# Performance work log

Hardware: AMD Instinct MI355X
Metric: run time of the kernel (lower is better)

Reference implementation:

```python
"""One inference step of a 2-layer hybrid decoder trunk (RetNet retention / Hawk RG-LRU interleaved,
macaron half-step SwiGLU FFNs, DeepNorm post-LayerNorm), run for a prompt group and a sample group
that share all weights.

Inputs:
  x_prompt   (BATCH, SEQ, D_MODEL)        new sequences, positions 0..SEQ-1
  x_sample   (DEC_BATCH, DEC_SEQ, D_MODEL) new tokens at positions PAST_LEN..PAST_LEN+DEC_SEQ-1
  state_ret  (N_RET_LAYERS, DEC_BATCH, RET_HEADS, RET_DK, RET_DV)  retention recurrent state
  state_conv (N_REC_LAYERS, DEC_BATCH, CONV_W-1, D_RNN)            last conv-input rows
  state_lru  (N_REC_LAYERS, DEC_BATCH, D_RNN)                      RG-LRU hidden state
  weights (see setup_inputs)
Output tuple:
  (y_prompt (BATCH, SEQ, D_MODEL),
   y_sample (DEC_BATCH, DEC_SEQ, D_MODEL),
   new_ret_prompt  (N_RET_LAYERS, BATCH, RET_HEADS, RET_DK, RET_DV),
   new_conv_prompt (N_REC_LAYERS, BATCH, CONV_W-1, D_RNN),
   new_lru_prompt  (N_REC_LAYERS, BATCH, D_RNN),
   new_ret_sample  (N_RET_LAYERS, DEC_BATCH, RET_HEADS, RET_DK, RET_DV),
   new_conv_sample (N_REC_LAYERS, DEC_BATCH, CONV_W-1, D_RNN),
   new_lru_sample  (N_REC_LAYERS, DEC_BATCH, D_RNN))
"""
import math
import jax, jax.numpy as jnp
from jax import lax

D_MODEL = 1024
BATCH = 8
SEQ = 2048
DEPTH = 2
DEC_BATCH = 128
DEC_SEQ = 4
PAST_LEN = 16384

N_MIXERS = 2
N_RET_LAYERS = (DEPTH + 1) // 2
N_REC_LAYERS = DEPTH // 2
RET_HEADS = 4
RET_DK = D_MODEL // RET_HEADS
RET_DV = 2 * D_MODEL // RET_HEADS
RET_QK = RET_HEADS * RET_DK
RET_VDIM = RET_HEADS * RET_DV
RET_CHUNK = 128
ROPE_BASE = 10000.0
D_RNN = 1280
LRU_BLOCKS = 8
LRU_BS = D_RNN // LRU_BLOCKS
CONV_W = 4
LRU_C = 8.0
D_FF = 2816
ALPHA = (2.0 * DEPTH) ** 0.25
BETA = (8.0 * DEPTH) ** -0.25
LN_EPS = 1e-5
GN_EPS = 1e-6


def layer_norm(x, g, b):
    xf = x.astype(jnp.float32)
    mu = jnp.mean(xf, -1, keepdims=True)
    var = jnp.mean(jnp.square(xf - mu), -1, keepdims=True)
    return ((xf - mu) * lax.rsqrt(var + LN_EPS) * g + b).astype(x.dtype)


def swiglu(x, w_in, w_out):
    g, u = jnp.split(x @ w_in, 2, axis=-1)
    return (jax.nn.silu(g) * u) @ w_out


def rotary(x, pos):
    half = x.shape[-1] // 2
    inv = ROPE_BASE ** (-jnp.arange(half, dtype=jnp.float32) / half)
    ang = pos.astype(jnp.float32)[:, None] * inv[None, :]
    cos, sin = jnp.cos(ang), jnp.sin(ang)
    x1, x2 = x[..., :half], x[..., half:]
    return jnp.concatenate([x1 * cos - x2 * sin, x1 * sin + x2 * cos], axis=-1)


def retention_log_gamma():
    return jnp.log1p(-jnp.exp2(-5.0 - jnp.arange(RET_HEADS, dtype=jnp.float32)))


def retention_chunkwise(q, k, v, s0):
    B, H, T, dk = q.shape
    dv = v.shape[-1]
    C = math.gcd(T, RET_CHUNK)
    n = T // C
    lg = retention_log_gamma()
    idx = jnp.arange(C, dtype=jnp.float32)
    rel = idx[:, None] - idx[None, :]
    dmask = jnp.where(rel >= 0, jnp.exp(lg[:, None, None] * jnp.maximum(rel, 0.0)), 0.0)
    q_dec = jnp.exp(lg[:, None] * (idx + 1.0))[:, :, None]
    k_dec = jnp.exp(lg[:, None] * (C - 1.0 - idx))[:, :, None]
    chunk_dec = jnp.exp(lg * C)[:, None, None]

    def to_chunks(a):
        return a.reshape(B, H, n, C, a.shape[-1]).transpose(2, 0, 1, 3, 4)

    def step(s, qkv):
        qc, kc, vc = qkv
        scores = jnp.einsum('bhcd,bhed->bhce', qc, kc) * dmask
        o = (jnp.einsum('bhce,bhev->bhcv', scores, vc)
             + jnp.einsum('bhcd,bhdv->bhcv', qc * q_dec, s))
        s = s * chunk_dec + jnp.einsum('bhcd,bhcv->bhdv', kc * k_dec, vc)
        return s, o

    s, o = lax.scan(step, s0, (to_chunks(q), to_chunks(k), to_chunks(v)))
    o = o.transpose(1, 2, 0, 3, 4).reshape(B, H, T, dv)
    return o, s


def retention_mixer(x, pos, s0, w_in, gn_g, w_out):
    B, T, _ = x.shape
    proj = x @ w_in
    q, k, v, g = jnp.split(proj, [RET_QK, 2 * RET_QK, 2 * RET_QK + RET_VDIM], axis=-1)

    def heads(a, d):
        return a.reshape(B, T, RET_HEADS, d).transpose(0, 2, 1, 3).astype(jnp.float32)

    q = rotary(heads(q, RET_DK), pos)
    k = rotary(heads(k, RET_DK), pos) * (RET_DK ** -0.5)
    v = heads(v, RET_DV)
    o, s = retention_chunkwise(q, k, v, s0.astype(jnp.float32))
    mu = jnp.mean(o, -1, keepdims=True)
    var = jnp.mean(jnp.square(o - mu), -1, keepdims=True)
    o = ((o - mu) * lax.rsqrt(var + GN_EPS)).transpose(0, 2, 1, 3).reshape(B, T, RET_VDIM) * gn_g
    y = (jax.nn.silu(g.astype(jnp.float32)) * o).astype(x.dtype) @ w_out
    return y, s


def rglru_mixer(x, conv_buf, h0, w_in, conv_w, conv_b, w_a, b_a, w_i, b_i, lam, w_out):
    B, T, _ = x.shape
    gate_br, xb = jnp.split(x @ w_in, 2, axis=-1)
    gate_br = jax.nn.gelu(gate_br, approximate=True)
    xp = jnp.concatenate([conv_buf.astype(xb.dtype), xb], axis=1)
    xc = conv_b + sum(conv_w[j] * xp[:, j:j + T] for j in range(CONV_W))
    new_buf = xp[:, T:]
    xcb = xc.reshape(B, T, LRU_BLOCKS, LRU_BS)
    r = jax.nn.sigmoid(jnp.einsum('btni,nij->btnj', xcb, w_a).reshape(B, T, D_RNN) + b_a)
    i = jax.nn.sigmoid(jnp.einsum('btni,nij->btnj', xcb, w_i).reshape(B, T, D_RNN) + b_i)
    log_a = -LRU_C * r.astype(jnp.float32) * jax.nn.softplus(-lam.astype(jnp.float32))
    a = jnp.exp(log_a)
    u = jnp.sqrt(-jnp.expm1(2.0 * log_a)) * (i * xc).astype(jnp.float32)

    def step(h, au):
        a_t, u_t = au
        h = a_t * h + u_t
        return h, h

    h_last, hs = lax.scan(step, h0.astype(jnp.float32), (a.transpose(1, 0, 2), u.transpose(1, 0, 2)))
    hs = hs.transpose(1, 0, 2).astype(x.dtype)
    y = (gate_br * hs) @ w_out
    return y, new_buf, h_last


def trunk(x, pos, ret_states, conv_states, lru_states, ln_g, ln_b, ffn1_w_in, ffn1_w_out,
          ffn2_w_in, ffn2_w_out, ret_w_in, ret_gn_g, ret_w_out, rec_w_in, rec_conv_w, rec_conv_b,
          rec_w_a, rec_b_a, rec_w_i, rec_b_i, rec_lam, rec_w_out):
    new_ret, new_conv, new_lru = [], [], []
    for layer in range(DEPTH):
        j = layer // N_MIXERS
        x = layer_norm(ALPHA * x + 0.5 * swiglu(x, ffn1_w_in[layer], ffn1_w_out[layer]),
                       ln_g[layer, 0], ln_b[layer, 0])
        if layer % N_MIXERS == 0:
            m, s = retention_mixer(x, pos, ret_states[j], ret_w_in[j], ret_gn_g[j], ret_w_out[j])
            new_ret.append(s)
        else:
            m, cb, h = rglru_mixer(x, conv_states[j], lru_states[j], rec_w_in[j], rec_conv_w[j],
                                   rec_conv_b[j], rec_w_a[j], rec_b_a[j], rec_w_i[j], rec_b_i[j],
                                   rec_lam[j], rec_w_out[j])
            new_conv.append(cb)
            new_lru.append(h)
        x = layer_norm(ALPHA * x + m, ln_g[layer, 1], ln_b[layer, 1])
        x = layer_norm(ALPHA * x + 0.5 * swiglu(x, ffn2_w_in[layer], ffn2_w_out[layer]),
                       ln_g[layer, 2], ln_b[layer, 2])
    return x, jnp.stack(new_ret), jnp.stack(new_conv), jnp.stack(new_lru)


def setup_inputs(seed: int = 0) -> dict:
    key = jax.random.key(seed)
    ks = jax.random.split(key, 32)
    f32 = jnp.float32
    nrm = lambda k, shape, s: jax.random.normal(k, shape, f32) * s
    u = jax.random.uniform(ks[24], (N_REC_LAYERS, D_RNN), f32, 0.9, 0.999)
    a0 = u ** (1.0 / LRU_C)
    return {
        'x_prompt': nrm(ks[0], (BATCH, SEQ, D_MODEL), 1.0),
        'x_sample': nrm(ks[1], (DEC_BATCH, DEC_SEQ, D_MODEL), 1.0),
        'state_ret': nrm(ks[2], (N_RET_LAYERS, DEC_BATCH, RET_HEADS, RET_DK, RET_DV), 0.5),
        'state_conv': nrm(ks[3], (N_REC_LAYERS, DEC_BATCH, CONV_W - 1, D_RNN), 1.0),
        'state_lru': nrm(ks[4], (N_REC_LAYERS, DEC_BATCH, D_RNN), 0.5),
        'ln_g': 1.0 + nrm(ks[5], (DEPTH, 3, D_MODEL), 0.02),
        'ln_b': nrm(ks[6], (DEPTH, 3, D_MODEL), 0.02),
        'ffn1_w_in': nrm(ks[7], (DEPTH, D_MODEL, 2 * D_FF), D_MODEL ** -0.5),
        'ffn1_w_out': nrm(ks[8], (DEPTH, D_FF, D_MODEL), BETA * D_FF ** -0.5),
        'ffn2_w_in': nrm(ks[9], (DEPTH, D_MODEL, 2 * D_FF), D_MODEL ** -0.5),
        'ffn2_w_out': nrm(ks[10], (DEPTH, D_FF, D_MODEL), BETA * D_FF ** -0.5),
        'ret_w_in': nrm(ks[11], (N_RET_LAYERS, D_MODEL, 2 * RET_QK + 2 * RET_VDIM), D_MODEL ** -0.5),
        'ret_gn_g': 1.0 + nrm(ks[12], (N_RET_LAYERS, RET_VDIM), 0.02),
        'ret_w_out': nrm(ks[13], (N_RET_LAYERS, RET_VDIM, D_MODEL), BETA * RET_VDIM ** -0.5),
        'rec_w_in': nrm(ks[14], (N_REC_LAYERS, D_MODEL, 2 * D_RNN), D_MODEL ** -0.5),
        'rec_conv_w': nrm(ks[15], (N_REC_LAYERS, CONV_W, D_RNN), CONV_W ** -0.5),
        'rec_conv_b': nrm(ks[16], (N_REC_LAYERS, D_RNN), 0.02),
        'rec_w_a': nrm(ks[17], (N_REC_LAYERS, LRU_BLOCKS, LRU_BS, LRU_BS), LRU_BS ** -0.5),
        'rec_b_a': nrm(ks[18], (N_REC_LAYERS, D_RNN), 0.02),
        'rec_w_i': nrm(ks[19], (N_REC_LAYERS, LRU_BLOCKS, LRU_BS, LRU_BS), LRU_BS ** -0.5),
        'rec_b_i': nrm(ks[20], (N_REC_LAYERS, D_RNN), 0.02),
        'rec_lam': jnp.log(a0) - jnp.log1p(-a0),
        'rec_w_out': nrm(ks[21], (N_REC_LAYERS, D_RNN, D_MODEL), BETA * D_RNN ** -0.5),
    }


def reference(x_prompt, x_sample, state_ret, state_conv, state_lru, ln_g, ln_b, ffn1_w_in,
              ffn1_w_out, ffn2_w_in, ffn2_w_out, ret_w_in, ret_gn_g, ret_w_out, rec_w_in,
              rec_conv_w, rec_conv_b, rec_w_a, rec_b_a, rec_w_i, rec_b_i, rec_lam, rec_w_out):
    weights = (ln_g, ln_b, ffn1_w_in, ffn1_w_out, ffn2_w_in, ffn2_w_out, ret_w_in, ret_gn_g,
               ret_w_out, rec_w_in, rec_conv_w, rec_conv_b, rec_w_a, rec_b_a, rec_w_i, rec_b_i,
               rec_lam, rec_w_out)
    bp, tp, _ = x_prompt.shape
    ts = x_sample.shape[1]
    zero_ret = jnp.zeros((N_RET_LAYERS, bp, RET_HEADS, RET_DK, RET_DV), jnp.float32)
    zero_conv = jnp.zeros((N_REC_LAYERS, bp, CONV_W - 1, D_RNN), x_prompt.dtype)
    zero_lru = jnp.zeros((N_REC_LAYERS, bp, D_RNN), jnp.float32)
    pos_prompt = jnp.arange(tp, dtype=jnp.int32)
    y_prompt, ret_p, conv_p, lru_p = trunk(x_prompt, pos_prompt, zero_ret, zero_conv, zero_lru, *weights)
    pos_sample = PAST_LEN + jnp.arange(ts, dtype=jnp.int32)
    y_sample, ret_s, conv_s, lru_s = trunk(x_sample, pos_sample, state_ret, state_conv, state_lru, *weights)
    return (y_prompt, y_sample, ret_p, conv_p, lru_p, ret_s, conv_s, lru_s)
```

## Files before the change

### kernel.hip

```cpp
#include <hip/hip_runtime.h>
#include <hip/hip_cooperative_groups.h>
#include <cstdio>
namespace cg = cooperative_groups;

#ifndef PER_PHASE_LAUNCH
#define PER_PHASE_LAUNCH 0
#endif

#define LAS __attribute__((address_space(3)))
typedef unsigned short bf16_t;
typedef short bf16x8 __attribute__((ext_vector_type(8)));
typedef float f32x4 __attribute__((ext_vector_type(4)));
typedef float f32x2 __attribute__((ext_vector_type(2)));
typedef unsigned u32x2 __attribute__((ext_vector_type(2)));
typedef unsigned u32x4 __attribute__((ext_vector_type(4)));

constexpr int DM = 1024, MP = 16384, MS = 512, MT = 16896, DFF = 2816, NFF = 5632, RV = 2048, NRET = 6144, DRNN = 1280, NREC = 2560;
constexpr float ALPHA = 1.41421356237309515f;
constexpr int NTHR = 512;
constexpr int LDS_BYTES = 161792;

constexpr size_t O_Y = 0, O_RETP = 17301504, O_CONVP = 21495808, O_LRUP = 21526528, O_RETS = 21536768, O_CONVS = 88645632, O_LRUS = 89137152;

constexpr size_t al256(size_t x) { return (x + 255) & ~(size_t)255; }
// ... 112 lines not shown
#define G_WAIT_V(n) asm volatile("s_waitcnt vmcnt(" #n ")" ::: "memory")
#define G_WAIT_L(n) asm volatile("s_waitcnt lgkmcnt(" #n ")" ::: "memory")
#define G_BAR __builtin_amdgcn_s_barrier()
#define G_SCHED __builtin_amdgcn_sched_barrier(0)
#define G_PTRS(u, pa, pb) do { if (SWAP && unit_swapped(u)) { const int wpn = (u).pn >= 24 ? (u).pn - 20 : (u).pn; pa = S.B + (size_t)wpn * tstep; pb = S.A + (size_t)(u).pm * tstep; } \
        else { pa = S.A + (size_t)(u).pm * tstep; pb = S.B + (size_t)(u).pn * tstep; } } while (0)
    Unit cur, nxt; int ui = 0;
    if (!S.next(0, cur)) return;
    f32x4 acc[2][2][4][2];
#pragma unroll
    for (int a = 0; a < 2; ++a)
#pragma unroll
        for (int b = 0; b < 2; ++b)
#pragma unroll
            for (int m = 0; m < 4; ++m)
#pragma unroll
                for (int n = 0; n < 2; ++n) acc[a][b][m][n] = (f32x4){0.f, 0.f, 0.f, 0.f};
    bf16x8 At[4][2], B0[2][2], B1[2][2];
    const char* cA; const char* cB; G_PTRS(cur, cA, cB);
    G_STAGE(G_SB(0, 0), cB); G_STAGE(G_SA(0, 0), cA); G_STAGE(G_SB(0, 1), cB + hstep); G_STAGE(G_SA(0, 1), cA + hstep);
    if (wr == 1) G_BAR;
    G_WAIT_V(4); G_BAR;
    G_STAGE(G_SB(1, 0), cB + kstep); G_STAGE(G_SA(1, 0), cA + kstep); G_STAGE(G_SB(1, 1), cB + hstep + kstep);
    G_WAIT_V(6); G_BAR;
    for (;;) {
        const bool has_next = S.next(ui + 1, nxt);
        const char* nA = cA; const char* nB = cB;
        if (has_next) G_PTRS(nxt, nA, nB);
        for (int t = 0; t < nt; t += 2) {
            const bool last = (t == nt - 2);
            const char* a1 = cA + (size_t)(t + 1) * kstep;
            const char* a2 = last ? nA : cA + (size_t)(t + 2) * kstep; const char* b2 = last ? nB : cB + (size_t)(t + 2) * kstep;
            const char* a3 = a2 + kstep; const char* b3 = b2 + kstep;
            G_LDB(B0, 0, 0); G_SCHED; G_LDA(At, 0, 0); G_STAGE(G_SA(1, 1), a1 + hstep);
            G_WAIT_L(8); G_BAR; G_WAIT_L(0); G_MMA(0, 0, At, B0); G_BAR; G_SCHED;
            G_LDB(B1, 0, 1); G_STAGE(G_SB(0, 0), b2);
            G_BAR; G_WAIT_L(0); G_MMA(0, 1, At, B1); G_BAR;
            G_LDA(At, 0, 1); G_STAGE(G_SA(0, 0), a2);
            G_BAR; G_WAIT_L(0); G_MMA(1, 0, At, B0); G_BAR; G_SCHED;
            G_STAGE(G_SB(0, 1), b2 + hstep);
            G_WAIT_V(6); G_BAR; G_MMA(1, 1, At, B1); G_BAR;
            G_LDB(B0, 1, 0); G_SCHED; G_LDA(At, 1, 0); G_STAGE(G_SA(0, 1), a2 + hstep);
            G_WAIT_L(8); G_BAR; G_WAIT_L(0); G_MMA(0, 0, At, B0); G_BAR; G_SCHED;
            G_LDB(B1, 1, 1); G_STAGE(G_SB(1, 0), b3);
            G_BAR; G_WAIT_L(0); G_MMA(0, 1, At, B1); G_BAR;
            G_LDA(At, 1, 1); G_STAGE(G_SA(1, 0), a3);
            G_BAR; G_WAIT_L(0); G_MMA(1, 0, At, B0); G_BAR; G_SCHED;
            G_STAGE(G_SB(1, 1), b3 + hstep);
            G_WAIT_V(6); G_BAR; G_MMA(1, 1, At, B1); G_BAR;
        }
        E(acc, cur, wr, wc, fr, fq);
        if (done_ctr && cur.pm >= 64) {
            __builtin_amdgcn_fence(__ATOMIC_RELEASE, "agent");
            asm volatile("s_waitcnt vmcnt(0)" ::: "memory");
            if (lane == 0) __hip_atomic_fetch_add(done_ctr, 1u, __ATOMIC_RELAXED, __HIP_MEMORY_SCOPE_AGENT);
        }
        if (!has_next) break;
#pragma unroll
        for (int a = 0; a < 2; ++a)
#pragma unroll
            for (int b = 0; b < 2; ++b)
#pragma unroll
                for (int m = 0; m < 4; ++m)
#pragma unroll
                    for (int n = 0; n < 2; ++n) acc[a][b][m][n] = (f32x4){0.f, 0.f, 0.f, 0.f};
        cur = nxt; cA = nA; cB = nB; ++ui;
    }
    G_WAIT_V(0);
    if (wr == 0) G_BAR;
    G_BAR;
#undef G_SA
#undef G_SB
#undef G_STAGE
#undef G_LDA
#undef G_LDB
#undef G_MMA
#undef G_WAIT_V
#undef G_WAIT_L
#undef G_BAR
#undef G_SCHED
#undef G_PTRS
}

__device__ __forceinline__ void ln_rows(const float* st, int row0, int fq, float (&mu)[2][4], float (&rs)[2][4]) {
#pragma unroll
    for (int ai = 0; ai < 2; ++ai)
#pragma unroll
        for (int m = 0; m < 4; ++m) {
            const float* p = st + (unsigned)((row0 + ai * HALF + m * 16) * 32 + fq * 8);
            const f32x4 a = *(const f32x4*)p, b = *(const f32x4*)(p + 4);
            float s = (a[0] + a[2]) + (b[0] + b[2]), q = (a[1] + a[3]) + (b[1] + b[3]);
            s += __shfl_xor(s, 16); q += __shfl_xor(q, 16); s += __shfl_xor(s, 32); q += __shfl_xor(q, 32);
            const float mean = s * (1.0f / 1024.0f), var = q * (1.0f / 1024.0f) - mean * mean;
            mu[ai][m] = mean; rs[ai][m] = rsqrtf(var + 1e-5f);
            if (m == 3) asm volatile("" ::: "memory");
        }
}
__device__ __forceinline__ void ln_rows4(const float* st, int row0, int fq, float (&mu)[4], float (&rs)[4]) {
#pragma unroll
    for (int m = 0; m < 4; ++m) {
        const float* p = st + (unsigned)((row0 + m * 16) * 32 + fq * 8);
        const f32x4 a = *(const f32x4*)p, b = *(const f32x4*)(p + 4);
        float s = (a[0] + a[2]) + (b[0] + b[2]), q = (a[1] + a[3]) + (b[1] + b[3]);
        s += __shfl_xor(s, 16); q += __shfl_xor(q, 16); s += __shfl_xor(s, 32); q += __shfl_xor(q, 32);
        const float mean = s * (1.0f / 1024.0f), var = q * (1.0f / 1024.0f) - mean * mean;
        mu[m] = mean; rs[m] = rsqrtf(var + 1e-5f);
    }
    asm volatile("" ::: "memory");
}
__device__ __forceinline__ void ln_tok4(const float* st, int tok0, int fr, float (&mu)[4], float (&rs)[4]) {
#pragma unroll
    for (int i = 0; i < 4; ++i) {
        const f32x2 v = *(const f32x2*)(st + (unsigned)((tok0 + i) * 32 + fr * 2));
        float s = v[0], q = v[1];
        s += __shfl_xor(s, 1); q += __shfl_xor(q, 1); s += __shfl_xor(s, 2); q += __shfl_xor(q, 2);
        s += __shfl_xor(s, 4); q += __shfl_xor(q, 4); s += __shfl_xor(s, 8); q += __shfl_xor(q, 8);
        const float mean = s * (1.0f / 1024.0f), var = q * (1.0f / 1024.0f) - mean * mean;
        mu[i] = mean; rs[i] = rsqrtf(var + 1e-5f);
    }
}

struct EpiFfnIn {
    bf16_t* h; const float* st; const float* c1; const float* c2; int ln;
    __device__ __forceinline__ void operator()(const f32x4 (&acc)[2][2][4][2], const Unit& u, int wr, int wc, int fr_, int fq_) const {
        int fr = fr_, fq = fq_; asm volatile("" : "+v"(fr), "+v"(fq));
        const int row0 = u.pm * BM + wr * 64 + fr;
        float mu[2][4], rs[2][4];
        if (ln) ln_rows(st, row0, fq, mu, rs);
        u32x2 hold[2][4];
#pragma unroll
        for (int n = 0; n < 2; ++n) {
            const int R = u.pn * BM + wc * 32 + n * 16 + fq * 4;
            f32x4 c1g = {0.f, 0.f, 0.f, 0.f}, c2g = c1g, c1u = c1g, c2u = c1g;
            if (ln) { c1g = *(const f32x4*)(c1 + R); c2g = *(const f32x4*)(c2 + R); c1u = *(const f32x4*)(c1 + R + HALF); c2u = *(const f32x4*)(c2 + R + HALF); }
#pragma unroll
            for (int ai = 0; ai < 2; ++ai)
#pragma unroll
                for (int m = 0; m < 4; ++m) {
                    f32x4 yg = acc[ai][0][m][n], yu = acc[ai][1][m][n];
                    if (ln) { yg = (yg - c1g * mu[ai][m]) * rs[ai][m] + c2g; yu = (yu - c1u * mu[ai][m]) * rs[ai][m] + c2u; }
                    u32x2 w; w[0] = pk_bf16(silu_(yg[0]) * yu[0], silu_(yg[1]) * yu[1]); w[1] = pk_bf16(silu_(yg[2]) * yu[2], silu_(yg[3]) * yu[3]);
                    if (n == 0) hold[ai][m] = w;
                    else { const u32x4 w4 = {hold[ai][m][0], hold[ai][m][1], w[0], w[1]};
                           *(u32x4*)(h + (size_t)(row0 + ai * HALF + m * 16) * DFF + u.pn * HALF + wc * 32 + fq * 8) = w4; }
                }
        }
    }
};

struct EpiOut {
    float* pre; bf16_t* xb; const float* st_prev; float* st_new; const float* g; const float* b; const float* xp; const float* xs; float scale; int raw;
    __device__ __forceinline__ void operator()(const f32x4 (&acc)[2][2][4][2], const Unit& u, int wr, int wc, int fr_, int fq_) const {
        int fr = fr_, fq = fq_; asm volatile("" : "+v"(fr), "+v"(fq));
        const int row0 = u.pm * BM + wr * 64 + fr, col0 = u.pn * BM + wc * 32 + fq * 4;
        float mu[2][4], rs[2][4];
        if (!raw) ln_rows(st_prev, row0, fq, mu, rs);
        float s[2][4], q[2][4];
#pragma unroll
        for (int ai = 0; ai < 2; ++ai)
#pragma unroll
            for (int m = 0; m < 4; ++m) { s[ai][m] = 0.f; q[ai][m] = 0.f; }
        const float* xr = (u.pm < 64) ? xp : xs - (size_t)MP * DM;
#pragma unroll
        for (int bj = 0; bj < 2; ++bj)
#pragma unroll
            for (int n = 0; n < 2; ++n) {
                const int col = col0 + bj * HALF + n * 16;
                f32x4 g4 = {1.f, 1.f, 1.f, 1.f}, b4 = {0.f, 0.f, 0.f, 0.f};
                if (!raw) { g4 = *(const f32x4*)(g + col); b4 = *(const f32x4*)(b + col); }
#pragma unroll
                for (int ai = 0; ai < 2; ++ai)
#pragma unroll
                    for (int m = 0; m < 4; ++m) {
                        const size_t off = (size_t)(row0 + ai * HALF + m * 16) * DM + col;
                        f32x4 r4;
                        if (raw) r4 = *(const f32x4*)(xr + off);
                        else { const u32x2 pw = *(const u32x2*)(xb + off); const f32x4 p4 = {bflo(pw[0]), bfhi(pw[0]), bflo(pw[1]), bfhi(pw[1])}; r4 = (p4 - mu[ai][m]) * rs[ai][m] * g4 + b4; }
                        const f32x4 v = r4 * ALPHA + acc[ai][bj][m][n] * scale;
                        u32x2 w; w[0] = pk_bf16(v[0], v[1]); w[1] = pk_bf16(v[2], v[3]);
                        *(u32x2*)(xb + off) = w;
                        s[ai][m] += (v[0] + v[1]) + (v[2] + v[3]);
                        q[ai][m] += (v[0] * v[0] + v[1] * v[1]) + (v[2] * v[2] + v[3] * v[3]);
                    }
            }
#pragma unroll
        for (int ai = 0; ai < 2; ++ai)
#pragma unroll
            for (int m = 0; m < 4; ++m) {
                float ss = s[ai][m], qq = q[ai][m];
                ss += __shfl_xor(ss, 16); qq += __shfl_xor(qq, 16); ss += __shfl_xor(ss, 32); qq += __shfl_xor(qq, 32);
                if (fq == 0) *(f32x2*)(st_new + (size_t)(row0 + ai * HALF + m * 16) * 32 + (u.pn * 4 + wc) * 2) = (f32x2){ss, qq};
            }
    }
};

struct EpiRetIn {
    unsigned char* ws;
    __device__ __forceinline__ void operator()(const f32x4 (&acc)[2][2][4][2], const Unit& u, int wr, int wc, int fr_, int fq_) const {
        int fr = fr_, fq = fq_; asm volatile("" : "+v"(fr), "+v"(fq));
        bf16_t* const q = (bf16_t*)(ws + WS_ACT + A_Q); bf16_t* const k = (bf16_t*)(ws + WS_ACT + A_K); bf16_t* const kT = (bf16_t*)(ws + WS_ACT + A_KT);
        bf16_t* const vT = (bf16_t*)(ws + WS_ACT + A_VT); bf16_t* const vs = (bf16_t*)(ws + WS_ACT + A_VS); bf16_t* const sg = (bf16_t*)(ws + WS_ACT + A_SG);
        const float* const st = (const float*)(ws + WS_STATS); const float* const c1 = (const float*)(ws + WS_C_RETIN); const float* const c2 = c1 + NRET;
        const float* const cosn = (const float*)(ws + WS_COS); const float* const sinn = (const float*)(ws + WS_SIN);
        const float* const cost = (const float*)(ws + WS_COST); const float* const sint = (const float*)(ws + WS_SINT);
        if (!unit_swapped(u)) {
            const int row0 = u.pm * BM + wr * 64 + fr;
            if (u.pn < 8) {
                const int hd = u.pn & 3; bf16_t* dst = (u.pn < 4) ? q : k; const float osc = (u.pn < 4) ? 1.0f : 0.0625f;
#pragma unroll
                for (int ai = 0; ai < 2; ++ai) {
                    float mu[4], rs[4]; ln_rows4(st, row0 + ai * HALF, fq, mu, rs);
#pragma unroll
                    for (int n = 0; n < 2; ++n) {
                        const int j = wc * 32 + n * 16 + fq * 4, R = u.pn * BM + j;
                        const f32x4 c1a = *(const f32x4*)(c1 + R), c2a = *(const f32x4*)(c2 + R), c1b = *(const f32x4*)(c1 + R + HALF), c2b = *(const f32x4*)(c2 + R + HALF);
#pragma unroll
                        for (int m = 0; m < 4; ++m) {
                            const int row = row0 + ai * HALF + m * 16;
                            const int tr = row < MP ? (row & 2047) : 2048 + ((row - MP) & 3);
                            const f32x4 cs = *(const f32x4*)(cosn + tr * 128 + j), sn = *(const f32x4*)(sinn + tr * 128 + j);
                            const f32x4 y1 = ((acc[ai][0][m][n] - c1a * mu[m]) * rs[m] + c2a) * osc, y2 = ((acc[ai][1][m][n] - c1b * mu[m]) * rs[m] + c2b) * osc;
                            const f32x4 o1 = y1 * cs - y2 * sn, o2 = y1 * sn + y2 * cs;
                            u32x2 w1, w2; w1[0] = pk_bf16(o1[0], o1[1]); w1[1] = pk_bf16(o1[2], o1[3]); w2[0] = pk_bf16(o2[0], o2[1]); w2[1] = pk_bf16(o2[2], o2[3]);
                            bf16_t* pq = dst + (size_t)row * 1024 + hd * 256 + j;
                            *(u32x2*)pq = w1; *(u32x2*)(pq + HALF) = w2;
                            if (u.pn >= 4 && u.pm < 64) {
                                const float kdv = __builtin_amdgcn_exp2f((float)(127 - (row & 127)) * __builtin_amdgcn_logf(1.0f - __builtin_amdgcn_exp2f(-5.0f - (float)hd)));
                                bf16_t* pk = kT + (size_t)(hd * 256 + j) * MP + row;
#pragma unroll
                                for (int i = 0; i < 4; ++i) {
                                    pk[(size_t)i * MP] = (bf16_t)(pk_bf16(o1[i] * kdv, 0.f) & 0xffffu);
                                    pk[(size_t)(HALF + i) * MP] = (bf16_t)(pk_bf16(o2[i] * kdv, 0.f) & 0xffffu);
                                }
                            }
                            if (m & 1) asm volatile("" ::: "memory");
                        }
                    }
                }
            } else {
                const bool isv = u.pn < 16;
                bf16_t* dst = isv ? vs - (size_t)MP * 2048 + (size_t)(u.pn - 8) * BM : sg + (size_t)(u.pn - 16) * BM;
#pragma unroll
                for (int ai = 0; ai < 2; ++ai) {
                    float mu[4], rs[4]; ln_rows4(st, row0 + ai * HALF, fq, mu, rs);
#pragma unroll
                    for (int bj = 0; bj < 2; ++bj)
#pragma unroll
                        for (int n = 0; n < 2; ++n) {
                            const int cc = bj * HALF + wc * 32 + n * 16 + fq * 4, R = u.pn * BM + cc;
                            const f32x4 c1a = *(const f32x4*)(c1 + R), c2a = *(const f32x4*)(c2 + R);
#pragma unroll
                            for (int m = 0; m < 4; ++m) {
                                const int row = row0 + ai * HALF + m * 16;
                                f32x4 y = (acc[ai][bj][m][n] - c1a * mu[m]) * rs[m] + c2a;
                                if (!isv) { y[0] = silu_(y[0]); y[1] = silu_(y[1]); y[2] = silu_(y[2]); y[3] = silu_(y[3]); }
                                u32x2 w; w[0] = pk_bf16(y[0], y[1]); w[1] = pk_bf16(y[2], y[3]);
                                *(u32x2*)(dst + (size_t)row * 2048 + cc) = w;
                            }
                            asm volatile("" ::: "memory");
                        }
                }
            }
        } else {
            const int wpn = u.pn >= 24 ? u.pn - 20 : u.pn;
            const int Rl = wr * 64 + fr;
            if (u.pn >= 24) {
                const int hd = u.pn - 24;
                const float l2g = log2f(1.0f - exp2f(-5.0f - (float)hd));
#pragma unroll
                for (int bj = 0; bj < 2; ++bj)
#pragma unroll
                    for (int n = 0; n < 2; ++n) {
                        const int tok0 = u.pm * BM + bj * HALF + wc * 32 + n * 16 + fq * 4;
                        float mu[4], rs[4]; ln_tok4(st, tok0, fr, mu, rs);
                        const int pos0 = tok0 & 2047;
                        f32x4 kd;
#pragma unroll
                        for (int i = 0; i < 4; ++i) kd[i] = 0.0625f * exp2f((float)(127 - ((pos0 + i) & 127)) * l2g);
                        const f32x4 mu4 = {mu[0], mu[1], mu[2], mu[3]}, rs4 = {rs[0], rs[1], rs[2], rs[3]};
#pragma unroll
                        for (int m = 0; m < 4; ++m) {
                            const int j = Rl + m * 16, Ra = wpn * BM + j;
                            const float c1a = c1[Ra], c2a = c2[Ra], c1b = c1[Ra + HALF], c2b = c2[Ra + HALF];
                            const f32x4 cs = *(const f32x4*)(cost + j * 2048 + pos0), sn = *(const f32x4*)(sint + j * 2048 + pos0);
                            const f32x4 y1 = (acc[0][bj][m][n] - mu4 * c1a) * rs4 + c2a, y2 = (acc[1][bj][m][n] - mu4 * c1b) * rs4 + c2b;
                            const f32x4 o1 = (y1 * cs - y2 * sn) * kd, o2 = (y1 * sn + y2 * cs) * kd;
                            u32x2 w1, w2; w1[0] = pk_bf16(o1[0], o1[1]); w1[1] = pk_bf16(o1[2], o1[3]); w2[0] = pk_bf16(o2[0], o2[1]); w2[1] = pk_bf16(o2[2], o2[3]);
                            *(u32x2*)(kT + (size_t)(hd * 256 + j) * MP + tok0) = w1;
                            *(u32x2*)(kT + (size_t)(hd * 256 + HALF + j) * MP + tok0) = w2;
                            if (m & 1) asm volatile("" ::: "memory");
                        }
                    }
            } else {
                float c1v[2][4], c2v[2][4];
#pragma unroll
                for (int ai = 0; ai < 2; ++ai)
#pragma unroll
                    for (int m = 0; m < 4; ++m) { const int Ra = wpn * BM + ai * HALF + Rl + m * 16; c1v[ai][m] = c1[Ra]; c2v[ai][m] = c2[Ra]; }
#pragma unroll
                for (int bj = 0; bj < 2; ++bj)
#pragma unroll
                    for (int n = 0; n < 2; ++n) {
                        const int tok0 = u.pm * BM + bj * HALF + wc * 32 + n * 16 + fq * 4;
                        float mu[4], rs[4]; ln_tok4(st, tok0, fr, mu, rs);
                        const f32x4 mu4 = {mu[0], mu[1], mu[2], mu[3]}, rs4 = {rs[0], rs[1], rs[2], rs[3]};
#pragma unroll
                        for (int ai = 0; ai < 2; ++ai)
#pragma unroll
                            for (int m = 0; m < 4; ++m) {
                                const int rl = ai * HALF + Rl + m * 16;
                                const f32x4 y = (acc[ai][bj][m][n] - mu4 * c1v[ai][m]) * rs4 + c2v[ai][m];
                                u32x2 w; w[0] = pk_bf16(y[0], y[1]); w[1] = pk_bf16(y[2], y[3]);
                                *(u32x2*)(vT + (size_t)((u.pn - 8) * BM + rl) * MP + tok0) = w;
                            }
                        asm volatile("" ::: "memory");
                    }
            }
        }
    }
};

struct EpiRecIn {
    bf16_t* gate; float* xbr; float* out; const float* st; const float* c1; const float* c2;
    __device__ __forceinline__ void operator()(const f32x4 (&acc)[2][2][4][2], const Unit& u, int wr, int wc, int fr_, int fq_) const {
        int fr = fr_, fq = fq_; asm volatile("" : "+v"(fr), "+v"(fq));
        const int row0 = u.pm * BM + wr * 64 + fr;
        float mu[2][4], rs[2][4];
        ln_rows(st, row0, fq, mu, rs);
        const bool isg = u.pn < 5;
#pragma unroll
        for (int bj = 0; bj < 2; ++bj)
#pragma unroll
            for (int n = 0; n < 2; ++n) {
                const int R = u.pn * BM + bj * HALF + wc * 32 + n * 16 + fq * 4;
                const f32x4 c1a = *(const f32x4*)(c1 + R), c2a = *(const f32x4*)(c2 + R);
#pragma unroll
                for (int ai = 0; ai < 2; ++ai)
#pragma unroll
                    for (int m = 0; m < 4; ++m) {
                        const int row = row0 + ai * HALF + m * 16;
                        f32x4 y = (acc[ai][bj][m][n] - c1a * mu[ai][m]) * rs[ai][m] + c2a;
                        if (isg) {
                            u32x2 w; w[0] = pk_bf16(gelu_tanh_(y[0]), gelu_tanh_(y[1])); w[1] = pk_bf16(gelu_tanh_(y[2]), gelu_tanh_(y[3]));
                            *(u32x2*)(gate + (size_t)row * DRNN + R) = w;
                        } else {
                            const int ch = R - DRNN;
                            *(f32x4*)(xbr + (size_t)row * DRNN + ch) = y;
                            if (row < MP) { const int t = row & 2047; if (t >= 2045) *(f32x4*)(out + O_CONVP + (size_t)((row >> 11) * 3 + (t - 2045)) * DRNN + ch) = y; }
                            else { const int sr = row - MP, t = sr & 3; if (t >= 1) *(f32x4*)(out + O_CONVS + (size_t)((sr >> 2) * 3 + (t - 1)) * DRNN + ch) = y; }
                        }
                    }
            }
    }
};

__device__ __forceinline__ void prep_wtask(const float* W, int K, int N, int n0, int k0, int klen, bf16_t* Bt, int rbase, const float* g, const float* b, float* c1, float* c2, LAS unsigned char* lds, const int tid, const bool perm = false) {
    const int cn = tid & 63, kr = tid >> 6;
    LAS bf16_t* T = (LAS bf16_t*)lds;
    LAS float* red = (LAS float*)(lds + 16640);
    float c1a = 0.f, c2a = 0.f;
    float v[16], vn[16];
#pragma unroll
    for (int kk = 0; kk < 16; ++kk) v[kk] = W[(size_t)(k0 + kk * 8 + kr) * N + n0 + cn];
    for (int kb = k0; kb < k0 + klen; kb += 128) {
        if (kb + 128 < k0 + klen) {
#pragma unroll
            for (int kk = 0; kk < 16; ++kk) vn[kk] = W[(size_t)(kb + 128 + kk * 8 + kr) * N + n0 + cn];
        }
#pragma unroll
        for (int kk = 0; kk < 16; ++kk) {
            const int row = kb + kk * 8 + kr;
            float wv = v[kk];
            if (g) { wv = v[kk] * g[row]; c2a += v[kk] * b[row]; }
            const unsigned r = pk_bf16(wv, wv) & 0xffffu;
            if (g) c1a += __uint_as_float(r << 16);
            T[cn * 130 + kk * 8 + kr] = (bf16_t)r;
        }
        __syncthreads();
#pragma unroll
        for (int h2 = 0; h2 < 2; ++h2) {
            const int orow = tid >> 3, ch = (tid & 7) + h2 * 8;
            const LAS unsigned* src = (const LAS unsigned*)(T + orow * 130 + ch * 8);
            u32x4 w; w[0] = src[0]; w[1] = src[1]; w[2] = src[2]; w[3] = src[3];
            const int oslot = perm ? (orow & 32) + 16 * ((orow >> 2) & 1) + 4 * ((orow >> 3) & 3) + (orow & 3) : orow;
            *(u32x4*)(Bt + (size_t)(rbase + oslot) * K + kb + ch * 8) = w;
        }
        __syncthreads();
#pragma unroll
        for (int kk = 0; kk < 16; ++kk) v[kk] = vn[kk];
    }
    if (g) {
        red[kr * 64 + cn] = c1a; red[512 + kr * 64 + cn] = c2a;
        __syncthreads();
        if (tid < 64) { float s1 = 0.f, s2 = 0.f;
#pragma unroll
            for (int r = 0; r < 8; ++r) { s1 += red[r * 64 + tid]; s2 += red[512 + r * 64 + tid]; }
            const int cslot = perm ? (tid & 32) + 16 * ((tid >> 2) & 1) + 4 * ((tid >> 3) & 3) + (tid & 3) : tid;
            c1[rbase + cslot] = s1; c2[rbase + cslot] = s2; }
        __syncthreads();
    }
}
__device__ __forceinline__ int ffn_rowmap(int n0) { return n0 < DFF ? (n0 >> 7) * 256 + (n0 & 127) : ((n0 - DFF) >> 7) * 256 + 128 + ((n0 - DFF) & 127); }

__device__ __forceinline__ int prep_decode(int list, int a) {
    if (list == 1) {
        if (a < 88) return a;
        if (a < 176) return 176 + (a - 88);
        if (a < 208) return 488 + (a - 176);
        if (a < 240) return 552 + (a - 208);
        if (a < 240 + 2625) return 680 + (a - 240);
        return 4105;
    }
    if (list == 2) {
        if (a < 88) return 88 + a;
        if (a < 176) return 264 + (a - 88);
        if (a < 216) return 448 + (a - 176);
        if (a < 248) return 520 + (a - 216);
        if (a < 280) return 584 + (a - 248);
        if (a < 312) return 648 + (a - 280);
        if (a < 344) return 616 + (a - 312);
        return 3305 + (a - 344);
    }
    if (list == 3) return 352 + a;
    return a;
}
__device__ __forceinline__ void phase_prep(const Params& p, LAS unsigned char* lds, const int list, const int first, const int stride) {
    unsigned char* ws = p.ws;
    const int tid = otid();
    constexpr int T_FIN = 88 * 4, T_RETIN = 96, T_RECIN = 40, T_FOUT = 16 * 2 * 4, T_RETOUT = 32, T_RECOUT = 32;
    constexpr int T_W = T_FIN + T_RETIN + T_RECIN + T_FOUT + T_RETOUT + T_RECOUT;
    constexpr int T_X = (MT * DM) / 8192;
    constexpr int T_ROPE = 513, T_WAI = 800, T_MISC = 1;
    constexpr int T_ALL = T_W + T_X + T_ROPE + T_WAI + T_MISC;
    const int n_tasks = list == 0 ? T_ALL : list == 1 ? 2866 : list == 2 ? 1144 : 96;
    for (int a_ = first; a_ < n_tasks; a_ += stride) {
        const int t = prep_decode(list, a_);
        if (t < T_W) {
            int q = t;
            if (q < T_FIN) {
                const int w = q / 88, nt = q % 88;
                const float* W = (w < 2 ? p.ffn1_w_in : p.ffn2_w_in) + (size_t)(w & 1) * DM * NFF;
                bf16_t* Bt = (bf16_t*)(ws + (w == 0 ? WS_WF1IN0 : w == 1 ? WS_WF1IN1 : w == 2 ? WS_WF2IN0 : WS_WF2IN1));
                const float* g = nullptr; const float* b = nullptr; float* c1 = nullptr;
                if (w == 1) { g = p.ln_g + (0 * 3 + 2) * DM; b = p.ln_b + (0 * 3 + 2) * DM; c1 = (float*)(ws + WS_C_F1IN1); }
                if (w == 2) { g = p.ln_g + (0 * 3 + 1) * DM; b = p.ln_b + (0 * 3 + 1) * DM; c1 = (float*)(ws + WS_C_F2IN0); }
                if (w == 3) { g = p.ln_g + (1 * 3 + 1) * DM; b = p.ln_b + (1 * 3 + 1) * DM; c1 = (float*)(ws + WS_C_F2IN1); }
                prep_wtask(W, DM, NFF, nt * 64, 0, DM, Bt, ffn_rowmap(nt * 64), g, b, c1, c1 + NFF, lds, tid, true);
                continue;
            }
            q -= T_FIN;
            if (q < T_RETIN) { float* c1 = (float*)(ws + WS_C_RETIN);
                prep_wtask(p.ret_w_in, DM, NRET, q * 64, 0, DM, (bf16_t*)(ws + WS_WRETIN), q * 64, p.ln_g + 0, p.ln_b + 0, c1, c1 + NRET, lds, tid); continue; }
            q -= T_RETIN;
            if (q < T_RECIN) { float* c1 = (float*)(ws + WS_C_RECIN);
                prep_wtask(p.rec_w_in, DM, NREC, q * 64, 0, DM, (bf16_t*)(ws + WS_WRECIN), q * 64, p.ln_g + 3 * DM, p.ln_b + 3 * DM, c1, c1 + NREC, lds, tid); continue; }
            q -= T_RECIN;
            if (q < T_FOUT) {
                const int w = q / 32, r = q % 32, nt = r / 2, kc = r % 2;
                const float* W = (w < 2 ? p.ffn1_w_out : p.ffn2_w_out) + (size_t)(w & 1) * DFF * DM;
                bf16_t* Bt = (bf16_t*)(ws + (w == 0 ? WS_WF1OUT0 : w == 1 ? WS_WF1OUT1 : w == 2 ? WS_WF2OUT0 : WS_WF2OUT1));
                prep_wtask(W, DFF, DM, nt * 64, kc * 1408, 1408, Bt, nt * 64, nullptr, nullptr, nullptr, nullptr, lds, tid); continue;
            }
            q -= T_FOUT;
            if (q < T_RETOUT) { prep_wtask(p.ret_w_out, RV, DM, (q >> 1) * 64, (q & 1) * 1024, 1024, (bf16_t*)(ws + WS_WRETOUT), (q >> 1) * 64, nullptr, nullptr, nullptr, nullptr, lds, tid); continue; }
            q -= T_RETOUT;
            prep_wtask(p.rec_w_out, DRNN, DM, (q >> 1) * 64, (q & 1) * 640, 640, (bf16_t*)(ws + WS_WRECOUT), (q >> 1) * 64, nullptr, nullptr, nullptr, nullptr, lds, tid);
            continue;
        }
        int q = t - T_W;
        if (q < T_X) {
            const size_t e0 = (size_t)q * 8192 + (size_t)tid * 16;
            const float* src = e0 < (size_t)MP * DM ? p.x_prompt + e0 : p.x_sample + (e0 - (size_t)MP * DM);
            const f32x4 a = *(const f32x4*)src, b = *(const f32x4*)(src + 4), c = *(const f32x4*)(src + 8), d = *(const f32x4*)(src + 12);
            u32x4 w0, w1; w0[0] = pk_bf16(a[0], a[1]); w0[1] = pk_bf16(a[2], a[3]); w0[2] = pk_bf16(b[0], b[1]); w0[3] = pk_bf16(b[2], b[3]);
            w1[0] = pk_bf16(c[0], c[1]); w1[1] = pk_bf16(c[2], c[3]); w1[2] = pk_bf16(d[0], d[1]); w1[3] = pk_bf16(d[2], d[3]);
            bf16_t* dst = (bf16_t*)(ws + WS_XB16) + e0;
            *(u32x4*)dst = w0; *(u32x4*)(dst + 8) = w1;
            continue;
        }
        q -= T_X;
        if (q < T_ROPE) {
            const int tr = q * 4 + (tid >> 7), j = tid & 127;
            const int pos = tr < 2048 ? tr : 16384 + (tr - 2048);
            const float inv = exp2f(-(float)j * (13.287712379549449f / 128.0f));
            const float ang = (float)pos * inv;
            const double ad = (double)ang, nn = rint(ad * 0.15915494309189535), rr = ad - nn * 6.283185307179586;
            const float rf = (float)rr, cv = cosf(rf), sv = sinf(rf);
            ((float*)(ws + WS_COS))[tr * 128 + j] = cv; ((float*)(ws + WS_SIN))[tr * 128 + j] = sv;
            if (tr < 2048) { ((float*)(ws + WS_COST))[j * 2048 + tr] = cv; ((float*)(ws + WS_SINT))[j * 2048 + tr] = sv; }
            continue;
        }
        q -= T_ROPE;
        if (q < T_WAI) {
            const int e = q * 512 + tid;
            const int mat = e / 204800, r = e % 204800, nb = r / 25600, r2 = r % 25600, jj = r2 / 160, ii = r2 % 160;
            const float v = (mat ? p.rec_w_i : p.rec_w_a)[(size_t)nb * 25600 + ii * 160 + jj];
            ((bf16_t*)(ws + (mat ? WS_WI : WS_WA)))[(size_t)nb * 25600 + jj * 160 + ii] = (bf16_t)(pk_bf16(v, v) & 0xffffu);
            continue;
        }
        for (int i = tid; i < 64 * 16 * 16; i += NTHR) ((unsigned*)(ws + WS_FLAGS))[i] = 0u;
        for (int i = tid; i < DRNN; i += NTHR) { const float z = -p.rec_lam[i]; ((float*)(ws + WS_SPL))[i] = 8.0f * (fmaxf(z, 0.f) + log1pf(__expf(-fabsf(z)))); }
    }
}

__device__ __forceinline__ void ret_prompt_unit(const Params& p, int u, LAS unsigned char* lds) {
    const int tid = otid(), wid = tid >> 6, lane = tid & 63, fr = lane & 15, fq = lane >> 4;
    const int b = u >> 5, hd = (u >> 3) & 3, js = u & 7;
    const float l2g = log2f(1.0f - exp2f(-5.0f - (float)hd));
    constexpr int QH = 0, KH = 34816, KT = 0, ST = 69632, PP = 103424, VT = 138240;
    unsigned char* ws = p.ws;
    for (int i = tid; i < 33792 / 16; i += NTHR) *(LAS u32x4*)(lds + ST + i * 16) = (u32x4){0u, 0u, 0u, 0u};
    f32x4 S[2][4];
#pragma unroll
    for (int a = 0; a < 2; ++a)
#pragma unroll
        for (int c = 0; c < 4; ++c) S[a][c] = (f32x4){0.f, 0.f, 0.f, 0.f};
    const bf16_t* qg = (const bf16_t*)(ws + WS_ACT + A_Q) + (size_t)(b * 2048) * 1024 + hd * 256;
    const bf16_t* kg = (const bf16_t*)(ws + WS_ACT + A_K) + (size_t)(b * 2048) * 1024 + hd * 256;
    const bf16_t* ktg = (const bf16_t*)(ws + WS_ACT + A_KT) + (size_t)(hd * 256) * MP + b * 2048;
    const bf16_t* vtg = (const bf16_t*)(ws + WS_ACT + A_VT) + (size_t)(hd * 512 + js * 64) * MP + b * 2048;
    bf16_t* og = (bf16_t*)(ws + WS_ACT + A_O) + (size_t)(b * 2048) * 2048 + hd * 512 + js * 64;
    const int wm = wid >> 1, wn = wid & 1;
    const int sw = (((fr >> 2) ^ (fr >> 3)) & 1) << 4;
    const float cd = exp2f(128.0f * l2g);
    const float gam_inv = exp2f(-l2g); const float ginv[4] = {1.0f, gam_inv, gam_inv * gam_inv, gam_inv * gam_inv * gam_inv};
    u32x4 rq[4], rk[4], rv[2];
    const int lr = tid >> 4, lc = tid & 15;
    const int lcs = (lc * 16) ^ ((((lr >> 2) ^ (lr >> 3)) & 1) << 4);
#define RET_LD_QK(T0_, hh_) do { _Pragma("unroll") for (int it = 0; it < 4; ++it) { \
        rq[it] = *(const u32x4*)(qg + (size_t)((T0_) + lr + it * 32) * 1024 + (hh_) * 128 + lc * 8); \
        rk[it] = *(const u32x4*)(kg + (size_t)((T0_) + lr + it * 32) * 1024 + (hh_) * 128 + lc * 8); } } while (0)
#define RET_ST_QK() do { _Pragma("unroll") for (int it = 0; it < 4; ++it) { \
        *(LAS u32x4*)(lds + QH + (lr + it * 32) * 272 + lcs) = rq[it]; *(LAS u32x4*)(lds + KH + (lr + it * 32) * 272 + lcs) = rk[it]; } } while (0)
#define RET_LD_VT(T0_) do { _Pragma("unroll") for (int it = 0; it < 2; ++it) rv[it] = *(const u32x4*)(vtg + (size_t)(lr + it * 32) * MP + (T0_) + lc * 8); } while (0)
#define RET_ST_VT() do { _Pragma("unroll") for (int it = 0; it < 2; ++it) *(LAS u32x4*)(lds + VT + (lr + it * 32) * 272 + lcs) = rv[it]; } while (0)
#define RET_LD_KT(T0_) do { _Pragma("unroll") for (int it = 0; it < 4; ++it) { \
        rq[it] = *(const u32x4*)(ktg + (size_t)(lr + it * 32) * MP + (T0_) + lc * 8); rk[it] = *(const u32x4*)(ktg + (size_t)(128 + lr + it * 32) * MP + (T0_) + lc * 8); } } while (0)
#define RET_ST_KT() do { _Pragma("unroll") for (int it = 0; it < 4; ++it) { \
        *(LAS u32x4*)(lds + KT + (lr + it * 32) * 272 + lcs) = rq[it]; *(LAS u32x4*)(lds + KT + (128 + lr + it * 32) * 272 + lcs) = rk[it]; } } while (0)
    RET_LD_QK(0, 0); RET_LD_VT(0);
    __syncthreads();
    for (int c = 0; c < 16; ++c) {
        const int T0 = c * 128;
        f32x4 Pa[2][4], O1[2][2];
#pragma unroll
        for (int a = 0; a < 2; ++a) {
#pragma unroll
            for (int d = 0; d < 4; ++d) Pa[a][d] = (f32x4){0.f, 0.f, 0.f, 0.f};
            O1[a][0] = (f32x4){0.f, 0.f, 0.f, 0.f}; O1[a][1] = (f32x4){0.f, 0.f, 0.f, 0.f};
        }
        for (int hh = 0; hh < 2; ++hh) {
            RET_ST_QK();
            if (hh == 0) RET_ST_VT();
            __syncthreads();
            if (hh == 0) RET_LD_QK(T0, 1); else RET_LD_KT(T0);
#pragma unroll 1
            for (int ks = 0; ks < 4; ++ks) {
                bf16x8 qf[2], kf[4], sf[2];
#pragma unroll
                for (int mt = 0; mt < 2; ++mt) qf[mt] = *(const LAS bf16x8*)(lds + QH + (32 * wm + 16 * mt + fr) * 272 + ((ks * 64 + fq * 16) ^ sw));
#pragma unroll
                for (int nt = 0; nt < 4; ++nt) kf[nt] = *(const LAS bf16x8*)(lds + KH + (64 * wn + 16 * nt + fr) * 272 + ((ks * 64 + fq * 16) ^ sw));
#pragma unroll
                for (int n2 = 0; n2 < 2; ++n2) sf[n2] = *(const LAS bf16x8*)(lds + ST + (32 * wn + 16 * n2 + fr) * 528 + (((hh * 128 + ks * 32) * 2 + fq * 16) ^ sw));
#pragma unroll
                for (int mt = 0; mt < 2; ++mt) {
#pragma unroll
                    for (int nt = 0; nt < 4; ++nt) Pa[mt][nt] = mfma16(kf[nt], qf[mt], Pa[mt][nt]);
#pragma unroll
                    for (int n2 = 0; n2 < 2; ++n2) O1[mt][n2] = mfma16(sf[n2], qf[mt], O1[mt][n2]);
                }
            }
            __syncthreads();
        }
        int dl = 32 * wm + fr - 64 * wn - 4 * fq;
        asm volatile("" : "+v"(dl));
        {
            float rf[2], cf[4];
#pragma unroll
            for (int mt = 0; mt < 2; ++mt) rf[mt] = __builtin_amdgcn_exp2f((float)(32 * wm + 16 * mt + fr) * l2g);
#pragma unroll
            for (int nt = 0; nt < 4; ++nt) cf[nt] = __builtin_amdgcn_exp2f(-(float)(64 * wn + 16 * nt + 4 * fq) * l2g);
#pragma unroll
            for (int mt = 0; mt < 2; ++mt)
#pragma unroll
                for (int nt = 0; nt < 4; ++nt) {
                    const int cc = 32 * wm + 16 * mt + fr, e0 = 64 * wn + 16 * nt + 4 * fq;
                    const float rc = rf[mt] * cf[nt];
                    float v[4];
#pragma unroll
                    for (int i = 0; i < 4; ++i) { const int d = dl + 16 * mt - 16 * nt - i; v[i] = d >= 0 ? Pa[mt][nt][i] * (rc * ginv[i]) : 0.f; }
                    u32x2 w; w[0] = pk_bf16(v[0], v[1]); w[1] = pk_bf16(v[2], v[3]);
                    *(LAS u32x2*)(lds + PP + cc * 272 + ((e0 * 2) ^ sw)) = w;
                }
        }
        RET_ST_KT();
        __syncthreads();
        if (c < 15) { RET_LD_QK(T0 + 128, 0); RET_LD_VT(T0 + 128); }
#pragma unroll
        for (int mt = 0; mt < 2; ++mt) { const float qd = exp2f((float)(32 * wm + 16 * mt + fr + 1) * l2g); O1[mt][0] *= qd; O1[mt][1] *= qd; }
#pragma unroll
        for (int a = 0; a < 2; ++a)
#pragma unroll
            for (int d = 0; d < 4; ++d) S[a][d] *= cd;
#pragma unroll 1
        for (int ks = 0; ks < 4; ++ks) {
            bf16x8 pf[2], vf[2], af[2], bfr[4];
#pragma unroll
            for (int mt = 0; mt < 2; ++mt) pf[mt] = *(const LAS bf16x8*)(lds + PP + (32 * wm + 16 * mt + fr) * 272 + ((ks * 64 + fq * 16) ^ sw));
#pragma unroll
            for (int n2 = 0; n2 < 2; ++n2) vf[n2] = *(const LAS bf16x8*)(lds + VT + (32 * wn + 16 * n2 + fr) * 272 + ((ks * 64 + fq * 16) ^ sw));
#pragma unroll
            for (int mt = 0; mt < 2; ++mt) af[mt] = *(const LAS bf16x8*)(lds + KT + (32 * wid + 16 * mt + fr) * 272 + ((ks * 64 + fq * 16) ^ sw));
#pragma unroll
            for (int nt = 0; nt < 4; ++nt) bfr[nt] = *(const LAS bf16x8*)(lds + VT + (16 * nt + fr) * 272 + ((ks * 64 + fq * 16) ^ sw));
#pragma unroll
            for (int mt = 0; mt < 2; ++mt) {
#pragma unroll
                for (int n2 = 0; n2 < 2; ++n2) O1[mt][n2] = mfma16(vf[n2], pf[mt], O1[mt][n2]);
// ... 542 lines not shown
```

Baseline: 2.336 ms.

## Widen residual epilogue accesses to 16-byte and permute output-weight columns

The out-projection epilogue now processes eight contiguous columns per lane, doing 16-byte loads and stores of the bf16 residual instead of two 8-byte accesses. It also computes LayerNorm row stats per half-tile to cut register pressure. To keep column ownership consistent, the output-projection weight prep (FFN out, retention out, recurrent out) now passes the permute flag, so accumulator column pairs map to contiguous output columns. This relies on the weight permutation matching the new fq*8 indexing; a mismatch would silently corrupt results.

Result: no change. 2.303 ms (-1.4%).

```diff
diff --git a/kernel.hip b/kernel.hip
--- a/kernel.hip
+++ b/kernel.hip
@@ -288,45 +288,40 @@
     float* pre; bf16_t* xb; const float* st_prev; float* st_new; const float* g; const float* b; const float* xp; const float* xs; float scale; int raw;
     __device__ __forceinline__ void operator()(const f32x4 (&acc)[2][2][4][2], const Unit& u, int wr, int wc, int fr_, int fq_) const {
         int fr = fr_, fq = fq_; asm volatile("" : "+v"(fr), "+v"(fq));
-        const int row0 = u.pm * BM + wr * 64 + fr, col0 = u.pn * BM + wc * 32 + fq * 4;
-        float mu[2][4], rs[2][4];
-        if (!raw) ln_rows(st_prev, row0, fq, mu, rs);
-        float s[2][4], q[2][4];
-#pragma unroll
-        for (int ai = 0; ai < 2; ++ai)
-#pragma unroll
-            for (int m = 0; m < 4; ++m) { s[ai][m] = 0.f; q[ai][m] = 0.f; }
+        const int row0 = u.pm * BM + wr * 64 + fr, col0 = u.pn * BM + wc * 32 + fq * 8;
         const float* xr = (u.pm < 64) ? xp : xs - (size_t)MP * DM;
 #pragma unroll
-        for (int bj = 0; bj < 2; ++bj)
-#pragma unroll
-            for (int n = 0; n < 2; ++n) {
-                const int col = col0 + bj * HALF + n * 16;
-                f32x4 g4 = {1.f, 1.f, 1.f, 1.f}, b4 = {0.f, 0.f, 0.f, 0.f};
-                if (!raw) { g4 = *(const f32x4*)(g + col); b4 = *(const f32x4*)(b + col); }
-#pragma unroll
-                for (int ai = 0; ai < 2; ++ai)
-#pragma unroll
-                    for (int m = 0; m < 4; ++m) {
-                        const size_t off = (size_t)(row0 + ai * HALF + m * 16) * DM + col;
-                        f32x4 r4;
-                        if (raw) r4 = *(const f32x4*)(xr + off);
-                        else { const u32x2 pw = *(const u32x2*)(xb + off); const f32x4 p4 = {bflo(pw[0]), bfhi(pw[0]), bflo(pw[1]), bfhi(pw[1])}; r4 = (p4 - mu[ai][m]) * rs[ai][m] * g4 + b4; }
-                        const f32x4 v = r4 * ALPHA + acc[ai][bj][m][n] * scale;
-                        u32x2 w; w[0] = pk_bf16(v[0], v[1]); w[1] = pk_bf16(v[2], v[3]);
-                        *(u32x2*)(xb + off) = w;
-                        s[ai][m] += (v[0] + v[1]) + (v[2] + v[3]);
-                        q[ai][m] += (v[0] * v[0] + v[1] * v[1]) + (v[2] * v[2] + v[3] * v[3]);
-                    }
-            }
-#pragma unroll
-        for (int ai = 0; ai < 2; ++ai)
+        for (int ai = 0; ai < 2; ++ai) {
+            float mu[4], rs[4];
+            if (!raw) ln_rows4(st_prev, row0 + ai * HALF, fq, mu, rs);
+            float s[4] = {0.f, 0.f, 0.f, 0.f}, q[4] = {0.f, 0.f, 0.f, 0.f};
+#pragma unroll
+            for (int bj = 0; bj < 2; ++bj) {
+                const int col = col0 + bj * HALF;
+                f32x4 g4a = {1.f, 1.f, 1.f, 1.f}, g4b = g4a, b4a = {0.f, 0.f, 0.f, 0.f}, b4b = b4a;
+                if (!raw) { g4a = *(const f32x4*)(g + col); g4b = *(const f32x4*)(g + col + 4); b4a = *(const f32x4*)(b + col); b4b = *(const f32x4*)(b + col + 4); }
+#pragma unroll
+                for (int m = 0; m < 4; ++m) {
+                    const size_t off = (size_t)(row0 + ai * HALF + m * 16) * DM + col;
+                    f32x4 ra, rb;
+                    if (raw) { ra = *(const f32x4*)(xr + off); rb = *(const f32x4*)(xr + off + 4); }
+                    else { const u32x4 pw = *(const u32x4*)(xb + off);
+                           const f32x4 pa = {bflo(pw[0]), bfhi(pw[0]), bflo(pw[1]), bfhi(pw[1])}, pb = {bflo(pw[2]), bfhi(pw[2]), bflo(pw[3]), bfhi(pw[3])};
+                           ra = (pa - mu[m]) * rs[m] * g4a + b4a; rb = (pb - mu[m]) * rs[m] * g4b + b4b; }
+                    const f32x4 va = ra * ALPHA + acc[ai][bj][m][0] * scale, vb = rb * ALPHA + acc[ai][bj][m][1] * scale;
+                    u32x4 w; w[0] = pk_bf16(va[0], va[1]); w[1] = pk_bf16(va[2], va[3]); w[2] = pk_bf16(vb[0], vb[1]); w[3] = pk_bf16(vb[2], vb[3]);
+                    *(u32x4*)(xb + off) = w;
+                    s[m] += ((va[0] + va[1]) + (va[2] + va[3])) + ((vb[0] + vb[1]) + (vb[2] + vb[3]));
+                    q[m] += ((va[0] * va[0] + va[1] * va[1]) + (va[2] * va[2] + va[3] * va[3])) + ((vb[0] * vb[0] + vb[1] * vb[1]) + (vb[2] * vb[2] + vb[3] * vb[3]));
+                }
+            }
 #pragma unroll
             for (int m = 0; m < 4; ++m) {
-                float ss = s[ai][m], qq = q[ai][m];
+                float ss = s[m], qq = q[m];
                 ss += __shfl_xor(ss, 16); qq += __shfl_xor(qq, 16); ss += __shfl_xor(ss, 32); qq += __shfl_xor(qq, 32);
                 if (fq == 0) *(f32x2*)(st_new + (size_t)(row0 + ai * HALF + m * 16) * 32 + (u.pn * 4 + wc) * 2) = (f32x2){ss, qq};
             }
+        }
     }
 };
 
@@ -595,12 +590,12 @@
                 const int w = q / 32, r = q % 32, nt = r / 2, kc = r % 2;
                 const float* W = (w < 2 ? p.ffn1_w_out : p.ffn2_w_out) + (size_t)(w & 1) * DFF * DM;
                 bf16_t* Bt = (bf16_t*)(ws + (w == 0 ? WS_WF1OUT0 : w == 1 ? WS_WF1OUT1 : w == 2 ? WS_WF2OUT0 : WS_WF2OUT1));
-                prep_wtask(W, DFF, DM, nt * 64, kc * 1408, 1408, Bt, nt * 64, nullptr, nullptr, nullptr, nullptr, lds, tid); continue;
+                prep_wtask(W, DFF, DM, nt * 64, kc * 1408, 1408, Bt, nt * 64, nullptr, nullptr, nullptr, nullptr, lds, tid, true); continue;
             }
             q -= T_FOUT;
-            if (q < T_RETOUT) { prep_wtask(p.ret_w_out, RV, DM, (q >> 1) * 64, (q & 1) * 1024, 1024, (bf16_t*)(ws + WS_WRETOUT), (q >> 1) * 64, nullptr, nullptr, nullptr, nullptr, lds, tid); continue; }
+            if (q < T_RETOUT) { prep_wtask(p.ret_w_out, RV, DM, (q >> 1) * 64, (q & 1) * 1024, 1024, (bf16_t*)(ws + WS_WRETOUT), (q >> 1) * 64, nullptr, nullptr, nullptr, nullptr, lds, tid, true); continue; }
             q -= T_RETOUT;
-            prep_wtask(p.rec_w_out, DRNN, DM, (q >> 1) * 64, (q & 1) * 640, 640, (bf16_t*)(ws + WS_WRECOUT), (q >> 1) * 64, nullptr, nullptr, nullptr, nullptr, lds, tid);
+            prep_wtask(p.rec_w_out, DRNN, DM, (q >> 1) * 64, (q & 1) * 640, 640, (bf16_t*)(ws + WS_WRECOUT), (q >> 1) * 64, nullptr, nullptr, nullptr, nullptr, lds, tid, true);
             continue;
         }
         int q = t - T_W;
```
